# Performance work log

Measured on AMD Instinct MI355X. Metric: run time of the kernel, lower is better.

## Reference

```python
import math
import jax, jax.numpy as jnp
from jax import lax

D_MODEL = 1024
BATCH = 1
SEQ = 16384
DEPTH = 2

GRID_W = 64
CTX_LEN = 256
HEAD_DIM = 64
ROPE_THETA = 10000.0
ROPE_FREQS = HEAD_DIM // 4
Q_BLOCK = 128
RMS_EPS = 1e-6

CONV_W = D_MODEL // 2
GQA_HEADS = 8
KV_HEADS = 2
GQA_W = GQA_HEADS * HEAD_DIM
KV_W = KV_HEADS * HEAD_DIM
EV_IN = 3 * CONV_W + GQA_W + 2 * KV_W
EV_SPLITS = [CONV_W, 2 * CONV_W, 3 * CONV_W, 3 * CONV_W + GQA_W, 3 * CONV_W + GQA_W + KV_W]
EV_KV_OFF = 3 * CONV_W + GQA_W
EV_OUT = CONV_W + GQA_W

S5_W = D_MODEL // 2
S5_GROUP_CH = 16
S5_GROUPS = S5_W // S5_GROUP_CH
S5_STATE = 64
S5_DT_MIN = 1e-3
S5_DT_MAX = 1e-1
DIFF_HEADS = 4
DIFF_W = DIFF_HEADS * 2 * HEAD_DIM
OD_IN = S5_W + 3 * DIFF_W
OD_SPLITS = [S5_W, S5_W + DIFF_W, S5_W + 2 * DIFF_W]
OD_K_OFF = S5_W + DIFF_W
OD_OUT = S5_W + DIFF_W

D_FF = 2816

N_EVEN = (DEPTH + 1) // 2
N_ODD = DEPTH // 2
F32 = jnp.float32


def rmsnorm(x, g, eps=RMS_EPS):
    xf = x.astype(F32)
    y = xf * lax.rsqrt(jnp.mean(xf * xf, axis=-1, keepdims=True) + eps)
    return (y * g.astype(F32)).astype(x.dtype)


def modulate(x, g, shift, scale):
    return rmsnorm(x, g) * (1 + scale) + shift


def dwconv3(x, w):
    xp = jnp.pad(x, ((0, 0), (1, 1), (0, 0)))
    return xp[:, :-2] * w[0] + xp[:, 1:-1] * w[1] + xp[:, 2:] * w[2]


def rope_tables(rows):
    row = jnp.repeat(jnp.arange(rows, dtype=F32), GRID_W)
    col = jnp.tile(jnp.arange(GRID_W, dtype=F32), rows)
    inv = ROPE_THETA ** (-jnp.arange(ROPE_FREQS, dtype=F32) / ROPE_FREQS)
    ang = jnp.concatenate([row[:, None] * inv, col[:, None] * inv], axis=-1)
    return jnp.cos(ang), jnp.sin(ang)


def apply_rope(x, cos, sin):
    half = x.shape[-1] // 2
    bshape = (1, x.shape[1]) + (1,) * (x.ndim - 3) + (half,)
    cs = cos.reshape(bshape)
    sn = sin.reshape(bshape)
    xf = x.astype(F32).reshape(x.shape[:-1] + (half, 2))
    xe, xo = xf[..., 0], xf[..., 1]
    out = jnp.stack([xe * cs - xo * sn, xe * sn + xo * cs], axis=-1)
    return out.reshape(x.shape).astype(x.dtype)


def _blocks(x):
    b, l = x.shape[:2]
    return jnp.moveaxis(x.reshape((b, l // Q_BLOCK, Q_BLOCK) + x.shape[2:]), 1, 0)


def _unblocks(y):
    nb, b, qb = y.shape[:3]
    return jnp.moveaxis(y, 0, 1).reshape((b, nb * qb) + y.shape[3:])


def gqa_attention(q, k, v):
    b, l, h, d = q.shape
    kvh = k.shape[2]
    qg = q.reshape(b, l, kvh, h // kvh, d)
    scale = d ** -0.5

    def one_block(qb):
        s = jnp.einsum('bqkgd,bskd->bkgqs', qb, k).astype(F32) * scale
        p = jax.nn.softmax(s, axis=-1).astype(v.dtype)
        return jnp.einsum('bkgqs,bskd->bqkgd', p, v)

    o = _unblocks(lax.map(one_block, _blocks(qg)))
    return o.reshape(b, l, h * d)


def diff_attention(q, k, v, lam):
    scale = q.shape[-1] ** -0.5

    def one_block(qb):
        s = jnp.einsum('bqhcd,bshcd->bhcqs', qb, k).astype(F32) * scale
        p = jax.nn.softmax(s, axis=-1)
        a = (p[:, :, 0] - lam * p[:, :, 1]).astype(v.dtype)
        return jnp.einsum('bhqs,bshe->bqhe', a, v)

    return _unblocks(lax.map(one_block, _blocks(q)))


def s5_discretise(a_re, a_im, log_dt, b_re, b_im):
    dt = jnp.exp(log_dt)[:, None]
    mag = jnp.exp(a_re * dt)
    ab_re = mag * jnp.cos(a_im * dt)
    ab_im = mag * jnp.sin(a_im * dt)
    nr, ni = ab_re - 1.0, ab_im
    den = a_re * a_re + a_im * a_im
    cr = ((nr * a_re + ni * a_im) / den)[..., None]
    ci = ((ni * a_re - nr * a_im) / den)[..., None]
    bb_re = cr * b_re - ci * b_im
    bb_im = cr * b_im + ci * b_re
    return ab_re, ab_im, bb_re, bb_im


def _complex_affine_combine(e1, e2):
    a1r, a1i, b1r, b1i = e1
    a2r, a2i, b2r, b2i = e2
    return (a2r * a1r - a2i * a1i,
            a2r * a1i + a2i * a1r,
            a2r * b1r - a2i * b1i + b2r,
            a2r * b1i + a2i * b1r + b2i)


def s5_scan(bu_re, bu_im, ab_re, ab_im, h0, reverse):
    if h0 is not None:
        h0r, h0i = h0
        edge = -1 if reverse else 0
        bu_re = bu_re.at[:, edge].add(ab_re * h0r - ab_im * h0i)
        bu_im = bu_im.at[:, edge].add(ab_re * h0i + ab_im * h0r)
    a_re = jnp.broadcast_to(ab_re, bu_re.shape)
    a_im = jnp.broadcast_to(ab_im, bu_im.shape)
    _, _, hr, hi = lax.associative_scan(_complex_affine_combine, (a_re, a_im, bu_re, bu_im),
                                        reverse=reverse, axis=1)
    return hr, hi


def s5_input(ug, bb_re, bb_im):
    return (jnp.einsum('blgh,gph->blgp', ug, bb_re), jnp.einsum('blgh,gph->blgp', ug, bb_im))


def s5_readout(hr, hi, c_re, c_im):
    b, l, g, _ = hr.shape
    y = jnp.einsum('gcp,blgp->blgc', c_re, hr) - jnp.einsum('gcp,blgp->blgc', c_im, hi)
    return y.reshape(b, l, g * c_re.shape[1])


def s5_glu(y, u, d_skip, glu_w):
    z = jax.nn.gelu(y + d_skip.astype(F32) * u.astype(F32)).astype(u.dtype)
    val, gate = jnp.split(z @ glu_w, 2, axis=-1)
    return val * jax.nn.sigmoid(gate)


def s5_bidirectional(u, uc, a_re, a_im, log_dt, b_re, b_im, c_re, c_im, d_skip, glu_w, ctx_out):
    b, l, _ = u.shape
    ug = u.astype(F32).reshape(b, l, S5_GROUPS, S5_GROUP_CH)
    ucg = uc.astype(F32).reshape(b, uc.shape[1], S5_GROUPS, S5_GROUP_CH)
    ys, ycs = [], []
    for direction in range(2):
        rev = direction == 1
        ab_re, ab_im, bb_re, bb_im = s5_discretise(
            a_re[direction].astype(F32), a_im[direction].astype(F32), log_dt[direction].astype(F32),
            b_re[direction].astype(F32), b_im[direction].astype(F32))
        cr, ci = c_re[direction].astype(F32), c_im[direction].astype(F32)
        hcr, hci = s5_scan(*s5_input(ucg, bb_re, bb_im), ab_re, ab_im, None, rev)
        edge = 0 if rev else -1
        hr, hi = s5_scan(*s5_input(ug, bb_re, bb_im), ab_re, ab_im, (hcr[:, edge], hci[:, edge]), rev)
        ys.append(s5_readout(hr, hi, cr, ci))
        if ctx_out:
            ycs.append(s5_readout(hcr, hci, cr, ci))
    y = s5_glu(ys[0] + ys[1], u, d_skip, glu_w)
    yc = s5_glu(ycs[0] + ycs[1], uc, d_skip, glu_w) if ctx_out else None
    return y, yc


def conv_ffn(h, w_up, conv_w, conv_b, w_down):
    u = dwconv3(h @ w_up, conv_w) + conv_b
    a, g = jnp.split(u, 2, axis=-1)
    return (a * jax.nn.silu(g)) @ w_down


def mixer_conv_gqa(h, hc, w_in, conv_w, q_g, k_g, w_out, cos, sin, ctx_out):
    b, l, _ = h.shape
    cl = hc.shape[1]
    gb, gc, hv, q, k, v = jnp.split(h @ w_in, EV_SPLITS, axis=-1)
    y_conv = gb * dwconv3(gc * hv, conv_w)
    q = apply_rope(rmsnorm(q.reshape(b, l, GQA_HEADS, HEAD_DIM), q_g), cos, sin)
    k = apply_rope(rmsnorm(k.reshape(b, l, KV_HEADS, HEAD_DIM), k_g), cos, sin)
    v = v.reshape(b, l, KV_HEADS, HEAD_DIM)
    if ctx_out:
        cgb, cgc, chv, cq, ck, cv = jnp.split(hc @ w_in, EV_SPLITS, axis=-1)
    else:
        ck, cv = jnp.split(hc @ w_in[:, EV_KV_OFF:], [KV_W], axis=-1)
    kc = rmsnorm(ck.reshape(b, cl, KV_HEADS, HEAD_DIM), k_g)
    vc = cv.reshape(b, cl, KV_HEADS, HEAD_DIM)
    y_att = gqa_attention(q, jnp.concatenate([kc, k], axis=1), jnp.concatenate([vc, v], axis=1))
    y = jnp.concatenate([y_conv, y_att], axis=-1) @ w_out
    if not ctx_out:
        return y, None
    yc_conv = cgb * dwconv3(cgc * chv, conv_w)
    qc = rmsnorm(cq.reshape(b, cl, GQA_HEADS, HEAD_DIM), q_g)
    yc_att = gqa_attention(qc, kc, vc)
    yc = jnp.concatenate([yc_conv, yc_att], axis=-1) @ w_out
    return y, yc


def mixer_s5_diff(h, hc, w_in, a_re, a_im, log_dt, b_re, b_im, c_re, c_im, d_skip, glu_w,
                  lam_q1, lam_k1, lam_q2, lam_k2, subln_g, w_out, cos, sin, lam_init, ctx_out):
    b, l, _ = h.shape
    cl = hc.shape[1]
    u, q, k, v = jnp.split(h @ w_in, OD_SPLITS, axis=-1)
    if ctx_out:
        uc, qc, kc, vc = jnp.split(hc @ w_in, OD_SPLITS, axis=-1)
    else:
        uc = hc @ w_in[:, :S5_W]
        kc, vc = jnp.split(hc @ w_in[:, OD_K_OFF:], 2, axis=-1)
    y_s5, yc_s5 = s5_bidirectional(u, uc, a_re, a_im, log_dt, b_re, b_im, c_re, c_im, d_skip, glu_w, ctx_out)

    lam = (jnp.exp(jnp.sum(lam_q1.astype(F32) * lam_k1.astype(F32)))
           - jnp.exp(jnp.sum(lam_q2.astype(F32) * lam_k2.astype(F32))) + lam_init)
    q = apply_rope(q.reshape(b, l, DIFF_HEADS, 2, HEAD_DIM), cos, sin)
    k = apply_rope(k.reshape(b, l, DIFF_HEADS, 2, HEAD_DIM), cos, sin)
    v = v.reshape(b, l, DIFF_HEADS, 2 * HEAD_DIM)
    kc = kc.reshape(b, cl, DIFF_HEADS, 2, HEAD_DIM)
    vc = vc.reshape(b, cl, DIFF_HEADS, 2 * HEAD_DIM)
    o = diff_attention(q, jnp.concatenate([kc, k], axis=1), jnp.concatenate([vc, v], axis=1), lam)
    y_att = (rmsnorm(o, subln_g) * (1.0 - lam_init)).reshape(b, l, DIFF_W)
    y = jnp.concatenate([y_s5, y_att], axis=-1) @ w_out
    if not ctx_out:
        return y, None
    oc = diff_attention(qc.reshape(b, cl, DIFF_HEADS, 2, HEAD_DIM), kc, vc, lam)
    yc_att = (rmsnorm(oc, subln_g) * (1.0 - lam_init)).reshape(b, cl, DIFF_W)
    yc = jnp.concatenate([yc_s5, yc_att], axis=-1) @ w_out
    return y, yc


def setup_inputs(seed: int = 0) -> dict:
    key = jax.random.key(seed)
    ks = iter(jax.random.split(key, 40))

    def nrm(shape, std):
        return std * jax.random.normal(next(ks), shape, F32)

    def gain(shape):
        return 1.0 + nrm(shape, 0.02)

    d, ne, no = D_MODEL, N_EVEN, N_ODD
    p = {}
    p['x'] = nrm((BATCH, SEQ, d), 1.0)
    p['c'] = nrm((BATCH, d), 1.0)
    p['ctx'] = nrm((BATCH, CTX_LEN, d), 1.0)
# ... rest of the reference not shown
```

## Files before the change

### kernel.hip

```cpp
#include <hip/hip_runtime.h>
#include <hip/hip_cooperative_groups.h>
#include <stdint.h>
#include <stdio.h>
namespace cg = cooperative_groups;

#define DI __device__ __forceinline__
typedef unsigned short u16;
typedef short bf16x8 __attribute__((ext_vector_type(8)));
typedef float f32x16 __attribute__((ext_vector_type(16)));
typedef float f32x4 __attribute__((ext_vector_type(4)));
typedef __bf16 bf2_t __attribute__((ext_vector_type(2)));
typedef float f2_t __attribute__((ext_vector_type(2)));

constexpr int DM = 1024;
constexpr int LSEQ = 16384;
constexpr int CTXN = 256;
constexpr int MT = LSEQ + CTXN;
constexpr int DFF = 2816;
constexpr int NCHUNK = MT / 64;
constexpr int LDS_BYTES = 77824;
#ifndef REP_A
#define REP_A 1
#endif
#ifndef REP_G
// ... 605 lines not shown
    if (NCOMP == 2) { kr2 = *(const uint4*)(kg + (size_t)MT * 64 + (size_t)(kt) * 64 * 64); kr3 = *(const uint4*)(kg + (size_t)MT * 64 + (size_t)(kt) * 64 * 64 + 32 * 64); } \
    vr0 = *(const uint4*)(vg + (kt) * 64); vr1 = *(const uint4*)(vg + (size_t)32 * MT + (kt) * 64); \
    if (DV == 128) { vr2 = *(const uint4*)(vg + (size_t)64 * MT + (kt) * 64); vr3 = *(const uint4*)(vg + (size_t)96 * MT + (kt) * 64); } }
#define A_WRITE(buf) { char* sb_ = smem + (buf) * STG; \
    *(uint4*)(sb_ + ksl) = kr0; *(uint4*)(sb_ + ksl + 32 * 144) = kr1; \
    if (NCOMP == 2) { *(uint4*)(sb_ + KT + ksl) = kr2; *(uint4*)(sb_ + KT + ksl + 32 * 144) = kr3; } \
    *(uint4*)(sb_ + vsl) = vr0; *(uint4*)(sb_ + vsl + 32 * 144) = vr1; \
    if (DV == 128) { *(uint4*)(sb_ + vsl + 64 * 144) = vr2; *(uint4*)(sb_ + vsl + 96 * 144) = vr3; } }
  A_LOAD(0); A_WRITE(0); __syncthreads();
  for (int kt = 0; kt < nkt; ++kt) {
    const int ktn = (kt + 1 < nkt) ? kt + 1 : kt;
    A_LOAD(ktn);
    __builtin_amdgcn_sched_barrier(0);
    const char* sb = smem + (kt & 1) * STG;
    const char* kp = sb + kslot * KT + kperm(l31) * 144 + h * 16;
    f32x16 S0, S1;
    {
      bf16x8 a0 = *(const bf16x8*)(kp);
      bf16x8 a1 = *(const bf16x8*)(kp + 32 * 144);
      S0 = MFMA32(a0, qf[0], negm); S1 = MFMA32(a1, qf[0], negm);
    }
#pragma unroll
    for (int ks = 1; ks < 4; ++ks) {
      bf16x8 a0 = *(const bf16x8*)(kp + ks * 32);
      bf16x8 a1 = *(const bf16x8*)(kp + 32 * 144 + ks * 32);
      S0 = MFMA32(a0, qf[ks], S0);
      S1 = MFMA32(a1, qf[ks], S1);
    }
    const char* vp = sb + NCOMP * KT + l31 * 144 + h * 16;
    bf16x8 vfr[NDB][4];
    if (NCOMP == 1) {
#pragma unroll
      for (int kk = 0; kk < 4; ++kk)
#pragma unroll
        for (int d = 0; d < NDB; ++d) vfr[d][kk] = *(const bf16x8*)(vp + d * 32 * 144 + kk * 32);
      __builtin_amdgcn_sched_barrier(0);
    }
    float mx = fmaxf(S0[0], S1[0]);
#pragma unroll
    for (int i = 1; i < 16; ++i) mx = fmaxf(mx, fmaxf(S0[i], S1[i]));
    mx = fmaxf(mx, __shfl_xor(mx, 32));
    const bool recentre = (kt == 0) || (mx > 8.f);
    if (__any(recentre)) {
      const float delta = recentre ? mx : 0.f;
      const float alpha = __builtin_amdgcn_exp2f(-delta);
      m += delta;
      lsum *= alpha;
#pragma unroll
      for (int i = 0; i < 16; ++i) { negm[i] = -m; S0[i] -= delta; S1[i] -= delta; }
      if (NCOMP == 1) Lacc[0] *= alpha;
#pragma unroll
      for (int d = 0; d < NDB; ++d)
#pragma unroll
        for (int i = 0; i < 16; ++i) O[d][i] *= alpha;
    }
    if (NCOMP == 1) {
#pragma unroll
      for (int i = 0; i < 16; ++i) { S0[i] = __builtin_amdgcn_exp2f(S0[i]); S1[i] = __builtin_amdgcn_exp2f(S1[i]); }
    } else {
      float ps = 0.f;
#pragma unroll
      for (int i = 0; i < 16; ++i) { S0[i] = __builtin_amdgcn_exp2f(S0[i]); ps += S0[i]; }
#pragma unroll
      for (int i = 0; i < 16; ++i) { S1[i] = __builtin_amdgcn_exp2f(S1[i]); ps += S1[i]; }
      lsum += ps;
    }
    bf16x8 pf[4];
#pragma unroll
    for (int s2 = 0; s2 < 2; ++s2) {
      uint4 a, b;
      a.x = pk2(S0[8 * s2], S0[8 * s2 + 1]); a.y = pk2(S0[8 * s2 + 2], S0[8 * s2 + 3]);
      a.z = pk2(S0[8 * s2 + 4], S0[8 * s2 + 5]); a.w = pk2(S0[8 * s2 + 6], S0[8 * s2 + 7]);
      b.x = pk2(S1[8 * s2], S1[8 * s2 + 1]); b.y = pk2(S1[8 * s2 + 2], S1[8 * s2 + 3]);
      b.z = pk2(S1[8 * s2 + 4], S1[8 * s2 + 5]); b.w = pk2(S1[8 * s2 + 6], S1[8 * s2 + 7]);
      pf[s2] = __builtin_bit_cast(bf16x8, a);
      pf[2 + s2] = __builtin_bit_cast(bf16x8, b);
    }
#pragma unroll
    for (int kk = 0; kk < 4; ++kk)
#pragma unroll
      for (int d = 0; d < NDB; ++d) {
        bf16x8 vf;
        if (NCOMP == 1) vf = vfr[d][kk]; else vf = *(const bf16x8*)(vp + d * 32 * 144 + kk * 32);
        O[d] = MFMA32(vf, pf[kk], O[d]);
      }
    if (NCOMP == 1) {
#pragma unroll
      for (int kk = 0; kk < 4; ++kk) Lacc = MFMA32(ones, pf[kk], Lacc);
    }
    A_WRITE((kt + 1) & 1);
    __syncthreads();
  }
  const float ltot = (NCOMP == 1) ? __shfl(Lacc[0], l31) : lsum + __shfl_xor(lsum, 32);
  const float inv = 1.f / ltot;
  const int row = q0w + l31;
  if (NCOMP == 1) {
#pragma unroll
    for (int d = 0; d < NDB; ++d)
#pragma unroll
      for (int q = 0; q < 4; ++q) {
        const int dd = d * 32 + 8 * q + 4 * h;
        uint2 v; v.x = pk2(O[d][4 * q] * inv, O[d][4 * q + 1] * inv); v.y = pk2(O[d][4 * q + 2] * inv, O[d][4 * q + 3] * inv);
        *(uint2*)(A2 + tidx(ocol + dd, row, MT)) = v;
      }
  } else {
    float* ox = (float*)smem;
    const int ql = (w >> 1) * 32 + l31;
    if (w & 1) {
#pragma unroll
      for (int d = 0; d < NDB; ++d)
#pragma unroll
        for (int q = 0; q < 4; ++q) {
          const int dd = d * 32 + 8 * q + 4 * h;
          float4 v = make_float4(O[d][4 * q] * inv, O[d][4 * q + 1] * inv, O[d][4 * q + 2] * inv, O[d][4 * q + 3] * inv);
          *(float4*)(ox + ql * 132 + dd) = v;
        }
    }
    __syncthreads();
    if (!(w & 1)) {
      float ss = 0.f;
#pragma unroll
      for (int d = 0; d < NDB; ++d)
#pragma unroll
        for (int q = 0; q < 4; ++q) {
          const int dd = d * 32 + 8 * q + 4 * h;
          float4 o2 = *(const float4*)(ox + ql * 132 + dd);
          O[d][4 * q] = O[d][4 * q] * inv - lam * o2.x;
          O[d][4 * q + 1] = O[d][4 * q + 1] * inv - lam * o2.y;
          O[d][4 * q + 2] = O[d][4 * q + 2] * inv - lam * o2.z;
          O[d][4 * q + 3] = O[d][4 * q + 3] * inv - lam * o2.w;
          ss += O[d][4 * q] * O[d][4 * q] + O[d][4 * q + 1] * O[d][4 * q + 1] + O[d][4 * q + 2] * O[d][4 * q + 2] + O[d][4 * q + 3] * O[d][4 * q + 3];
        }
      ss += __shfl_xor(ss, 32);
      const float r = rsqrtf(ss * (1.f / 128.f) + 1e-6f) * (1.f - lam_init);
#pragma unroll
      for (int d = 0; d < NDB; ++d)
#pragma unroll
        for (int q = 0; q < 4; ++q) {
          const int dd = d * 32 + 8 * q + 4 * h;
          float4 gs = *(const float4*)(subln + dd);
          uint2 v; v.x = pk2(O[d][4 * q] * r * gs.x, O[d][4 * q + 1] * r * gs.y); v.y = pk2(O[d][4 * q + 2] * r * gs.z, O[d][4 * q + 3] * r * gs.w);
          *(uint2*)(A2 + tidx(ocol + dd, row, MT)) = v;
        }
    }
    __syncthreads();
  }
}

DI void s5_coeffs(const Params& p, int dir, int g, int pp, float& abr, float& abi, float& cr, float& ci) {
  const int idx = (dir * 32 + g) * 64 + pp;
  const float dt = expf(p.log_dt[dir * 32 + g]);
  const float are = p.a_re[idx], aim = p.a_im[idx];
  const float mag = expf(are * dt);
  float sn, cs; sincosf(aim * dt, &sn, &cs);
  abr = mag * cs; abi = mag * sn;
  const float nr = abr - 1.f, ni = abi;
  const float den = are * are + aim * aim;
  cr = (nr * are + ni * aim) / den;
  ci = (ni * are - nr * aim) / den;
}

template <bool OUT>
DI void s5_task(const Params& p, char* smem, int gp, int c, const u16* __restrict__ U1, u16* __restrict__ Z) {
  float* su = (float*)smem;
  u16* hm = (u16*)(smem + 8192);
  const int tid = threadIdx.x, lane = tid & 63, w = tid >> 6;
  const int gl = w >> 1, dir = w & 1, g = 2 * gp + gl;
  {
    const int t = tid >> 2, part = tid & 3;
    uint4 v = *(const uint4*)(U1 + (size_t)(c * 64 + t) * 512 + gp * 32 + part * 8);
    float* d = su + t * 32 + part * 8;
    d[0] = bflo(v.x); d[1] = bfhi(v.x); d[2] = bflo(v.y); d[3] = bfhi(v.y);
    d[4] = bflo(v.z); d[5] = bfhi(v.z); d[6] = bflo(v.w); d[7] = bfhi(v.w);
  }
  float abr, abi, cr, ci;
  s5_coeffs(p, dir, g, lane, abr, abi, cr, ci);
  float bbr[16], bbi[16];
  {
    const size_t bidx = ((size_t)(dir * 32 + g) * 64 + lane) * 16;
#pragma unroll
    for (int q = 0; q < 4; ++q) {
      float4 br = *(const float4*)(p.b_re + bidx + q * 4), bi = *(const float4*)(p.b_im + bidx + q * 4);
      bbr[4 * q] = cr * br.x - ci * bi.x; bbi[4 * q] = cr * bi.x + ci * br.x;
      bbr[4 * q + 1] = cr * br.y - ci * bi.y; bbi[4 * q + 1] = cr * bi.y + ci * br.y;
      bbr[4 * q + 2] = cr * br.z - ci * bi.z; bbi[4 * q + 2] = cr * bi.z + ci * br.z;
      bbr[4 * q + 3] = cr * br.w - ci * bi.w; bbi[4 * q + 3] = cr * bi.w + ci * br.w;
    }
  }
  float2* sp = (float2*)p.s5s + ((size_t)(dir * 32 + g) * NCHUNK + c) * 64 + lane;
  float hr = 0.f, hi = 0.f;
  if (OUT) { float2 h0 = *sp; hr = h0.x; hi = h0.y; }
  __syncthreads();
  for (int step = 0; step < 64; ++step) {
    const int t = dir ? 63 - step : step;
    const float* ur = su + t * 32 + gl * 16;
    float bur = 0.f, bui = 0.f;
#pragma unroll
    for (int q = 0; q < 4; ++q) {
      float4 u = *(const float4*)(ur + 4 * q);
      bur += bbr[4 * q] * u.x + bbr[4 * q + 1] * u.y + bbr[4 * q + 2] * u.z + bbr[4 * q + 3] * u.w;
      bui += bbi[4 * q] * u.x + bbi[4 * q + 1] * u.y + bbi[4 * q + 2] * u.z + bbi[4 * q + 3] * u.w;
    }
    const float nhr = abr * hr - abi * hi + bur;
    const float nhi = abr * hi + abi * hr + bui;
    hr = nhr; hi = nhi;
    if (OUT) {
      u16* hrow = hm + (gl * 64 + t) * 264 + dir * 128 + lane;
      hrow[0] = f2bf(hr); hrow[64] = f2bf(hi);
    }
  }
  if (!OUT) {
    *sp = make_float2(hr, hi);
    __syncthreads();
  } else {
    __syncthreads();
    const int l15 = lane & 15, lq = lane >> 4;
    f32x4 acc0 = {0.f, 0.f, 0.f, 0.f}, acc1 = {0.f, 0.f, 0.f, 0.f};
    const int tb0 = 2 * (w & 1);
#pragma unroll
    for (int kb = 0; kb < 8; ++kb) {
      const int k0 = kb * 32 + lq * 8;
      const int dk = k0 >> 7, rem = k0 & 127, isim = rem >> 6, pp = rem & 63;
      const float* cs = (isim ? p.c_im : p.c_re) + ((size_t)((dk * 32 + g) * 16 + l15)) * 64 + pp;
      const float sg = isim ? -1.f : 1.f;
      float4 c0 = *(const float4*)cs, c1 = *(const float4*)(cs + 4);
      uint4 bb; bb.x = pk2(sg * c0.x, sg * c0.y); bb.y = pk2(sg * c0.z, sg * c0.w); bb.z = pk2(sg * c1.x, sg * c1.y); bb.w = pk2(sg * c1.z, sg * c1.w);
      bf16x8 bfr = __builtin_bit_cast(bf16x8, bb);
      bf16x8 a0 = *(const bf16x8*)(hm + (gl * 64 + tb0 * 16 + l15) * 264 + k0);
      bf16x8 a1 = *(const bf16x8*)(hm + (gl * 64 + (tb0 + 1) * 16 + l15) * 264 + k0);
      acc0 = MFMA16(a0, bfr, acc0);
      acc1 = MFMA16(a1, bfr, acc1);
    }
    const float dsk = p.d_skip[g * 16 + l15];
#pragma unroll
    for (int j = 0; j < 4; ++j) {
      int t = tb0 * 16 + lq * 4 + j;
      float y = acc0[j] + dsk * su[t * 32 + gl * 16 + l15];
      Z[tidx(g * 16 + l15, c * 64 + t, MT)] = f2bf(gelu_tanh(y));
      t += 16;
      y = acc1[j] + dsk * su[t * 32 + gl * 16 + l15];
      Z[tidx(g * 16 + l15, c * 64 + t, MT)] = f2bf(gelu_tanh(y));
    }
    __syncthreads();
  }
}

DI void s5_carry(const Params& p) {
  if (blockIdx.x >= 16) return;
  const int s = blockIdx.x * 256 + threadIdx.x;
  const int dir = s >> 11, g = (s >> 6) & 31, pp = s & 63;
  float abr, abi, cr, ci;
  s5_coeffs(p, dir, g, pp, abr, abi, cr, ci);
#pragma unroll
  for (int q = 0; q < 6; ++q) { float nr = abr * abr - abi * abi, ni = 2.f * abr * abi; abr = nr; abi = ni; }
  float2* base = (float2*)p.s5s + ((size_t)(dir * 32 + g) * NCHUNK) * 64 + pp;
  float hr = 0.f, hi = 0.f;
  for (int b = 0; b < 10; ++b) {
    float2 tmp[26];
#pragma unroll
    for (int j = 0; j < 26; ++j) {
      const int step = b * 26 + j;
      const int c = dir == 0 ? step : (step < 4 ? 3 - step : 263 - step);
      tmp[j] = base[(size_t)c * 64];
    }
#pragma unroll
    for (int j = 0; j < 26; ++j) {
      const int step = b * 26 + j;
      const int c = dir == 0 ? step : (step < 4 ? 3 - step : 263 - step);
      base[(size_t)c * 64] = make_float2(hr, hi);
      const float nr = abr * hr - abi * hi + tmp[j].x;
      const float ni = abr * hi + abi * hr + tmp[j].y;
      hr = nr; hi = ni;
    }
  }
}

DI unsigned gb_ld(unsigned* p) { return __hip_atomic_load(p, __ATOMIC_RELAXED, __HIP_MEMORY_SCOPE_AGENT); }
DI unsigned gb_add(unsigned* p, unsigned v) { return __hip_atomic_fetch_add(p, v, __ATOMIC_RELAXED, __HIP_MEMORY_SCOPE_AGENT); }
DI void grid_barrier(unsigned* bar, unsigned& epoch) {
  asm volatile("s_waitcnt vmcnt(0)" ::: "memory");
  __syncthreads();
  if (threadIdx.x == 0) {
    __builtin_amdgcn_fence(__ATOMIC_RELEASE, "agent");
    asm volatile("s_waitcnt vmcnt(0)" ::: "memory");
    const unsigned grp = blockIdx.x & 15u;
    const unsigned ngb = (gridDim.x + 15u - grp) >> 4;
    const unsigned old = gb_add(&bar[64 * (1 + grp)], 1u);
    if (old + 1u == (epoch + 1u) * ngb) {
      const unsigned ot = gb_add(&bar[64 * 17], 1u);
      if (ot + 1u == (epoch + 1u) * 16u) __hip_atomic_store(&bar[0], epoch + 1u, __ATOMIC_RELAXED, __HIP_MEMORY_SCOPE_AGENT);
    }
    while (gb_ld(&bar[0]) < epoch + 1u) __builtin_amdgcn_s_sleep(1);
    __builtin_amdgcn_fence(__ATOMIC_ACQUIRE, "agent");
    asm volatile("s_waitcnt vmcnt(0)" ::: "memory");
  }
  epoch++;
  __syncthreads();
}

#define XB_TMO      128
#define XB_XCNT(j)  (256  + 64 * (j))
#define XB_XSUB(j)  (1280 + 64 * (j))
#define XB_XGEN(j)  (2304 + 64 * (j))
#define XB_TOP      3328
#define XB_TOPGEN   3392
#define XCD_BAR_WORDS 3456
#define XB_SPIN_CAP (1u << 18)
#define LAS __attribute__((address_space(3)))

__device__ __forceinline__ unsigned xb_ld(unsigned* p)              { return __hip_atomic_load(p, __ATOMIC_RELAXED, __HIP_MEMORY_SCOPE_AGENT); }
__device__ __forceinline__ unsigned xb_add(unsigned* p, unsigned v) { return __hip_atomic_fetch_add(p, v, __ATOMIC_RELAXED, __HIP_MEMORY_SCOPE_AGENT); }
__device__ __forceinline__ unsigned xb_xcc_id() { return (unsigned)__builtin_amdgcn_s_getreg((3 << 11) | 20) & 0xFu; }
#define XB_SPIN(cond, bar) do { unsigned _sp = 0; while (cond) { __builtin_amdgcn_s_sleep(1); \
    if ((++_sp & 255u) == 0u) { if (xb_ld(&(bar)[XB_TMO])) break; if (_sp > XB_SPIN_CAP) { atomicAdd(&(bar)[XB_TMO], 1u); break; } } } } while (0)

struct XcdBarrier {
    unsigned* bar; unsigned x;
    volatile LAS unsigned* st;
};

__device__ __forceinline__ XcdBarrier xcd_barrier_post(unsigned* bar, volatile LAS unsigned* st) {
    XcdBarrier b; b.bar = bar; b.x = xb_xcc_id(); b.st = st;
    if (threadIdx.x == 0) (void)xb_add(&bar[XB_XCNT(b.x)], 1u);
    return b;
}
__device__ __forceinline__ void xcd_barrier_complete(unsigned* bar, unsigned x, unsigned& nloc, unsigned& nx) {
    const unsigned G = gridDim.x * gridDim.y * gridDim.z;
    unsigned sum, cnt, mine, sp = 0u;
    for (;;) {
        sum = 0u; cnt = 0u; mine = 0u;
#pragma unroll
        for (unsigned j = 0; j < 16; ++j) { const unsigned c = xb_ld(&bar[XB_XCNT(j)]); sum += c; cnt += (c > 0u) ? 1u : 0u; mine = (j == x) ? c : mine; }
        if (sum == G) break;
        __builtin_amdgcn_s_sleep(1);
        if ((++sp & 255u) == 0u) { if (xb_ld(&bar[XB_TMO])) break; if (sp > XB_SPIN_CAP) { atomicAdd(&bar[XB_TMO], 1u); break; } }
    }
    nloc = mine > 0u ? mine : 1u; nx = cnt > 0u ? cnt : 1u;
}

__device__ __forceinline__ void xcd_barrier(const XcdBarrier& b) {
    asm volatile("s_waitcnt vmcnt(0)" ::: "memory");
    __syncthreads();
    if (threadIdx.x == 0) {
        unsigned* bar = b.bar;
        __builtin_amdgcn_s_waitcnt(0);
        unsigned nloc = b.st[0], nx = b.st[1];
        if (nloc == 0u) { xcd_barrier_complete(bar, b.x, nloc, nx); b.st[0] = nloc; b.st[1] = nx; }
        const unsigned old = xb_add(&bar[XB_XSUB(b.x)], 1u);
        const unsigned gen = old / nloc;
        if (old + 1u == (gen + 1u) * nloc) {
            __builtin_amdgcn_fence(__ATOMIC_RELEASE, "agent");
            asm volatile("s_waitcnt vmcnt(0)" ::: "memory");
            const unsigned og = xb_add(&bar[XB_TOP], 1u);
            const unsigned tg = og / nx;
            if (og + 1u == (tg + 1u) * nx) xb_add(&bar[XB_TOPGEN], 1u);
            else XB_SPIN(xb_ld(&bar[XB_TOPGEN]) == tg, bar);
            __builtin_amdgcn_fence(__ATOMIC_ACQUIRE, "agent");
            xb_add(&bar[XB_XGEN(b.x)], 1u);
            asm volatile("s_waitcnt vmcnt(0)" ::: "memory");
        } else {
            XB_SPIN(xb_ld(&bar[XB_XGEN(b.x)]) == gen, bar);
            __builtin_amdgcn_fence(__ATOMIC_ACQUIRE, "agent");
            asm volatile("s_waitcnt vmcnt(0)" ::: "memory");
        }
    }
    __syncthreads();
}


__global__ void __launch_bounds__(256, 2) fwd_megakernel(Params p) {
  extern __shared__ __attribute__((aligned(16))) char smem[];
  cg::grid_group grid = cg::this_grid();
  const size_t RW = (size_t)MT * DM;
  u16* A2 = p.H;
  u16* Qb = (u16*)p.Y;
  u16* Kb = Qb + RW / 2;
  u16* Vt = Kb + RW / 2;
  const float* mod0 = p.mod;
  const float* mod1 = p.mod + 2 * 6 * DM;

  unsigned epoch = 0; (void)epoch;
  __shared__ uint4 xb_words;
  if (threadIdx.x == 0) xb_words = make_uint4(0u, 0u, 0u, 0u);
  __syncthreads();
  const XcdBarrier xb = xcd_barrier_post(p.bar, (volatile LAS unsigned*)&xb_words);
  if (p.ph_lo < 0) grid.sync();
#define PHASE_BEGIN(k) if ((k) >= p.ph_lo && (k) < p.ph_hi) { if ((k) > p.ph_lo) xcd_barrier(xb);
#define PHASE_END }

  PHASE_BEGIN(0) for (int rep = 0; rep < REP_P; ++rep) phase_prep_weights(p, smem); PHASE_END

  PHASE_BEGIN(1)
    for (int rep = 0; rep < REP_O; ++rep) phase_rows<false, true>(p, 0, MT, p.ctx, p.x, nullptr, nullptr, nullptr, nullptr, 0, nullptr, mod0, 0, p.norm_pre, p.H);
  PHASE_END

  PHASE_BEGIN(2) {
    GemmDesc g{}; g.A = p.H; g.Bt = p.wt_in0; g.lda = DM; g.K = DM; g.nN = 18; g.tm0 = 0; g.nM = 65;
    g.d0 = p.big; g.ld0 = 1536; g.d1 = p.big + (size_t)MT * 1536; g.ld1 = 768; g.split = 1536;
    phase_gemm<EPI_SPLIT>(g, smem);
  } PHASE_END

  PHASE_BEGIN(3) {
    const u16* G = p.big; const u16* QKV = p.big + (size_t)MT * 1536;
    for (int rep = 0; rep < REP_O; ++rep) {
    qk_prep(QKV, 768, 0, 8, Qb, p.ev_q_norm, 0.125f * LOG2E, 0);
    qk_prep(QKV, 768, 512, 2, Kb, p.ev_k_norm, 1.f, 0);
    v_transpose(QKV, 768, 640, 128, Vt, smem);
    gated_conv(p, G, A2);
    }
  } PHASE_END

  PHASE_BEGIN(4) {
    const int w = threadIdx.x >> 6;
    const int nlat = 8 * 128, nctx = 8 * 2;
    for (int t0 = blockIdx.x; t0 < (nlat + nctx) * REP_A; t0 += gridDim.x) {
      const int t = t0 % (nlat + nctx);
      int head, q0, nkt;
      if (t < nlat) { head = t & 7; q0 = CTXN + (t >> 3) * 128; nkt = NCHUNK; }
      else { int tt = t - nlat; head = tt & 7; q0 = (tt >> 3) * 128; nkt = CTXN / 64; }
      attn_task<64, 1>(smem, Qb, Kb, Vt, head, 0, q0 + 32 * w, head >> 2, head >> 2, nkt, A2, 512 + head * 64, 0.f, 0.f, nullptr);
    }
  } PHASE_END

  PHASE_BEGIN(5) {
    GemmDesc g{}; g.A = A2; g.Bt = p.wt_out0; g.lda = DM; g.K = DM; g.nN = 8; g.tm0 = 0; g.nM = 65;
    g.d0 = p.Y; g.ld0 = DM;
    phase_gemm<EPI_F32>(g, smem);
  } PHASE_END

  PHASE_BEGIN(6)
    for (int rep = 0; rep < REP_O; ++rep) phase_rows<true, true>(p, 0, MT, p.ctx, p.x, p.xctx, p.out, (const u16*)p.Y, mod0, 2, p.norm_post, mod0, 3, p.norm_pre + DM, p.H);
  PHASE_END

  PHASE_BEGIN(7) {
    GemmDesc g{}; g.A = p.H; g.Bt = p.wt_up0; g.lda = DM; g.K = DM; g.nN = 44; g.tm0 = 0; g.nM = 67;
    g.d0 = p.big; g.cw = p.ffn_conv_w; g.cb = p.ffn_conv_b; g.zrow = (const u16*)(p.bar + 4096);
    phase_gemm<EPI_FFNUP>(g, smem);
  } PHASE_END

  PHASE_BEGIN(8) {
    GemmDesc g{}; g.A = p.big; g.Bt = p.wt_dn0; g.lda = DFF; g.K = DFF; g.nN = 8; g.tm0 = 0; g.nM = 65;
    g.d0 = p.Y; g.ld0 = DM;
    phase_gemm<EPI_F32>(g, smem);
  } PHASE_END

  PHASE_BEGIN(9)
    phase_rows<true, true>(p, 0, MT, p.xctx, p.out, p.xctx, p.out, (const u16*)p.Y, mod0, 5, p.norm_post + DM, mod1, 0, p.norm_pre + 2 * DM, p.H);
  PHASE_END

  u16* U1 = p.big;
  u16* QKV1 = p.big + (size_t)MT * 512;
  u16* Z = p.big + (size_t)MT * 2048;

  PHASE_BEGIN(10) {
    GemmDesc g{}; g.A = p.H; g.Bt = p.wt_in1; g.lda = DM; g.K = DM; g.nN = 16; g.tm0 = 0; g.nM = 65;
    g.d0 = U1; g.ld0 = 512; g.d1 = QKV1; g.ld1 = 1536; g.split = 512;
    phase_gemm<EPI_SPLIT>(g, smem);
  } PHASE_END

  PHASE_BEGIN(11) {
    for (int rep = 0; rep < REP_O; ++rep) {
    qk_prep(QKV1, 1536, 0, 8, Qb, nullptr, 0.125f * LOG2E, CTXN);
    qk_prep(QKV1, 1536, 512, 8, Kb, nullptr, 1.f, 0);
    v_transpose(QKV1, 1536, 1024, 512, Vt, smem);
    }
    for (int t0 = blockIdx.x; t0 < 16 * NCHUNK * REP_S; t0 += gridDim.x) { const int t = t0 % (16 * NCHUNK); s5_task<false>(p, smem, t & 15, t >> 4, U1, Z); }
  } PHASE_END

  PHASE_BEGIN(12) {
    s5_carry(p);
    float lam;
    {
      const int lane = threadIdx.x & 63;
      float s1 = wsum(p.lam_q1[lane] * p.lam_k1[lane]);
      float s2 = wsum(p.lam_q2[lane] * p.lam_k2[lane]);
      lam = expf(s1) - expf(s2) + 0.35550906759f;
    }
    const int w = threadIdx.x >> 6;
    for (int t0 = blockIdx.x; t0 < 4 * 256 * REP_A; t0 += gridDim.x) {
      const int t = t0 & 1023;
      const int head = t & 3, q0 = CTXN + (t >> 2) * 64;
      attn_task<128, 2>(smem, Qb, Kb, Vt, head * 2 + (w & 1), w & 1, q0 + 32 * (w >> 1), head * 2, head, NCHUNK, A2, 512 + head * 128,
                        lam, 0.35550906759f, p.subln);
    }
  } PHASE_END

  PHASE_BEGIN(13) {
    for (int t0 = blockIdx.x; t0 < 16 * (NCHUNK - 4) * REP_S; t0 += gridDim.x) { const int t = t0 % (16 * (NCHUNK - 4)); s5_task<true>(p, smem, t & 15, 4 + (t >> 4), U1, Z); }
  } PHASE_END

  PHASE_BEGIN(14) {
    GemmDesc g{}; g.A = Z; g.Bt = p.wt_glu; g.lda = 512; g.K = 512; g.nN = 8; g.tm0 = 1; g.nM = 64;
    g.d0 = A2; g.ld0 = DM;
    phase_gemm<EPI_GLU>(g, smem);
  } PHASE_END

  PHASE_BEGIN(15) {
    GemmDesc g{}; g.A = A2; g.Bt = p.wt_out1; g.lda = DM; g.K = DM; g.nN = 8; g.tm0 = 1; g.nM = 64;
    g.d0 = p.Y; g.ld0 = DM;
    phase_gemm<EPI_F32>(g, smem);
  } PHASE_END

  PHASE_BEGIN(16)
    phase_rows<true, true>(p, CTXN, MT, p.xctx, p.out, p.xctx, p.out, (const u16*)p.Y, mod1, 2, p.norm_post + 2 * DM, mod1, 3, p.norm_pre + 3 * DM, p.H);
  PHASE_END

  PHASE_BEGIN(17) {
    GemmDesc g{}; g.A = p.H; g.Bt = p.wt_up1; g.lda = DM; g.K = DM; g.nN = 44; g.tm0 = 2; g.nM = 65;
    g.d0 = p.big; g.cw = p.ffn_conv_w + 3 * 2 * DFF; g.cb = p.ffn_conv_b + 2 * DFF; g.zrow = (const u16*)(p.bar + 4096);
    phase_gemm<EPI_FFNUP>(g, smem);
  } PHASE_END

  PHASE_BEGIN(18) {
    GemmDesc g{}; g.A = p.big; g.Bt = p.wt_dn1; g.lda = DFF; g.K = DFF; g.nN = 8; g.tm0 = 1; g.nM = 64;
    g.d0 = p.Y; g.ld0 = DM;
    phase_gemm<EPI_F32>(g, smem);
  } PHASE_END

  PHASE_BEGIN(19)
    phase_rows<true, false>(p, CTXN, MT, p.xctx, p.out, p.xctx, p.out, (const u16*)p.Y, mod1, 5, p.norm_post + 3 * DM, nullptr, 0, nullptr, nullptr);
  PHASE_END
}

extern "C" void kernel_launch(void* const* d_in, const int* in_sizes, int n_in, void* d_out, int out_size, void* d_ws,
                              size_t ws_size, hipStream_t stream) {
  static int grid_blocks = 0;
  if (!grid_blocks) {
    hipFuncSetAttribute((const void*)fwd_megakernel, hipFuncAttributeMaxDynamicSharedMemorySize, LDS_BYTES);
    int dev = 0, cus = 0, per_cu = 0;
    hipGetDevice(&dev);
    hipDeviceGetAttribute(&cus, hipDeviceAttributeMultiprocessorCount, dev);
    hipOccupancyMaxActiveBlocksPerMultiprocessor(&per_cu, fwd_megakernel, 256, LDS_BYTES);
    if (per_cu > 2) per_cu = 2;
    grid_blocks = cus * per_cu;
  }
  Params p{};
  const float* const* in = (const float* const*)d_in;
  p.x = in[0]; p.c = in[1]; p.ctx = in[2]; p.c_ctx = in[3]; p.mod_w = in[4]; p.mod_b = in[5]; p.norm_pre = in[6]; p.norm_post = in[7];
  p.ffn_w_up = in[8]; p.ffn_conv_w = in[9]; p.ffn_conv_b = in[10]; p.ffn_w_down = in[11];
  p.ev_w_in = in[12]; p.ev_conv_w = in[13]; p.ev_q_norm = in[14]; p.ev_k_norm = in[15]; p.ev_w_out = in[16];
  p.od_w_in = in[17]; p.a_re = in[18]; p.a_im = in[19]; p.log_dt = in[20]; p.b_re = in[21]; p.b_im = in[22]; p.c_re = in[23]; p.c_im = in[24];
  p.d_skip = in[25]; p.glu_w = in[26]; p.lam_q1 = in[27]; p.lam_k1 = in[28]; p.lam_q2 = in[29]; p.lam_k2 = in[30]; p.subln = in[31]; p.od_w_out = in[32];
  p.out = (float*)d_out;
  char* ws = (char*)d_ws;
  size_t off = 0;
  auto take = [&](size_t bytes) { char* r = ws + off; off += (bytes + 255) & ~(size_t)255; return r; };
  p.wt_in0 = (u16*)take((size_t)2304 * 1024 * 2);
  p.wt_out0 = (u16*)take((size_t)1024 * 1024 * 2);
  p.wt_up0 = (u16*)take((size_t)2 * DFF * 1024 * 2);
  p.wt_dn0 = (u16*)take((size_t)1024 * DFF * 2);
  p.wt_in1 = (u16*)take((size_t)2048 * 1024 * 2);
  p.wt_glu = (u16*)take((size_t)1024 * 512 * 2);
  p.wt_out1 = (u16*)take((size_t)1024 * 1024 * 2);
  p.wt_up1 = (u16*)take((size_t)2 * DFF * 1024 * 2);
  p.wt_dn1 = (u16*)take((size_t)1024 * DFF * 2);
  p.mod = (float*)take((size_t)2 * 2 * 6 * DM * 4);
  p.xctx = (float*)take((size_t)CTXN * DM * 4);
  p.s5s = (float*)take((size_t)2 * 32 * NCHUNK * 64 * 8);
  p.H = (u16*)take((size_t)MT * DM * 2);
  p.Y = (float*)take((size_t)MT * DM * 4);
  p.big = (u16*)take((size_t)MT * DFF * 2);
  p.bar = (unsigned*)take(20480);
  p.ph_lo = 0; p.ph_hi = 20;
  if (off > ws_size) { fprintf(stderr, "workspace too small: need %zu have %zu\n", off, ws_size); }
  (void)hipMemsetAsync(p.bar, 0, 20480, stream);
  void* args[] = {&p};
  hipError_t e = hipLaunchCooperativeKernel((const void*)fwd_megakernel, dim3(grid_blocks), dim3(256), args, LDS_BYTES, stream);
  if (e != hipSuccess) fprintf(stderr, "cooperative launch failed: %s (grid %d)\n", hipGetErrorString(e), grid_blocks);
}
```

Measured before the change: 3.576 ms.

## Compute S5 chunk end-states via precomputed decay-weighted MFMA GEMM, pipeline scan loads

Replaces the per-chunk sequential S5 scan used to compute chunk final states with a matrix formulation. A weight matrix of powers of A-bar times B is built once in the prep phase and multiplied against the inputs with MFMA, so each chunk's end state becomes a GEMM instead of a 64-step recurrence. The output scan is rewritten as a persistent per-block loop that hoists the C fragments into registers and prefetches the next chunk's inputs and carry state. It also batches four steps of the B*u products ahead of the recurrence and uses fast __sinf/__cosf in s5_coeffs, which trades away some accuracy and relies on a hardcoded offset into the Y buffer for scratch space.

```diff
diff --git a/kernel.hip b/kernel.hip
--- a/kernel.hip
+++ b/kernel.hip
@@ -781,7 +781,7 @@
   const float dt = expf(p.log_dt[dir * 32 + g]);
   const float are = p.a_re[idx], aim = p.a_im[idx];
   const float mag = expf(are * dt);
-  float sn, cs; sincosf(aim * dt, &sn, &cs);
+  const float sn = __sinf(aim * dt), cs = __cosf(aim * dt);
   abr = mag * cs; abi = mag * sn;
   const float nr = abr - 1.f, ni = abi;
   const float den = are * are + aim * aim;
@@ -790,18 +790,14 @@
 }
 
 template <bool OUT>
-DI void s5_task(const Params& p, char* smem, int gp, int c, const u16* __restrict__ U1, u16* __restrict__ Z) {
+DI void s5_phase(const Params& p, char* smem, const u16* __restrict__ U1, u16* __restrict__ Z, int c0, int nch) {
   float* su = (float*)smem;
   u16* hm = (u16*)(smem + 8192);
   const int tid = threadIdx.x, lane = tid & 63, w = tid >> 6;
+  const int gp = blockIdx.x & 15;
   const int gl = w >> 1, dir = w & 1, g = 2 * gp + gl;
-  {
-    const int t = tid >> 2, part = tid & 3;
-    uint4 v = *(const uint4*)(U1 + (size_t)(c * 64 + t) * 512 + gp * 32 + part * 8);
-    float* d = su + t * 32 + part * 8;
-    d[0] = bflo(v.x); d[1] = bfhi(v.x); d[2] = bflo(v.y); d[3] = bfhi(v.y);
-    d[4] = bflo(v.z); d[5] = bfhi(v.z); d[6] = bflo(v.w); d[7] = bfhi(v.w);
-  }
+  const int ntask = 16 * nch;
+  if ((int)blockIdx.x >= ntask) return;
   float abr, abi, cr, ci;
   s5_coeffs(p, dir, g, lane, abr, abi, cr, ci);
   float bbr[16], bbi[16];
@@ -816,59 +812,191 @@
       bbr[4 * q + 3] = cr * br.w - ci * bi.w; bbi[4 * q + 3] = cr * bi.w + ci * br.w;
     }
   }
-  float2* sp = (float2*)p.s5s + ((size_t)(dir * 32 + g) * NCHUNK + c) * 64 + lane;
-  float hr = 0.f, hi = 0.f;
-  if (OUT) { float2 h0 = *sp; hr = h0.x; hi = h0.y; }
-  __syncthreads();
-  for (int step = 0; step < 64; ++step) {
-    const int t = dir ? 63 - step : step;
-    const float* ur = su + t * 32 + gl * 16;
-    float bur = 0.f, bui = 0.f;
-#pragma unroll
-    for (int q = 0; q < 4; ++q) {
-      float4 u = *(const float4*)(ur + 4 * q);
-      bur += bbr[4 * q] * u.x + bbr[4 * q + 1] * u.y + bbr[4 * q + 2] * u.z + bbr[4 * q + 3] * u.w;
-      bui += bbi[4 * q] * u.x + bbi[4 * q + 1] * u.y + bbi[4 * q + 2] * u.z + bbi[4 * q + 3] * u.w;
-    }
-    const float nhr = abr * hr - abi * hi + bur;
-    const float nhi = abr * hi + abi * hr + bui;
-    hr = nhr; hi = nhi;
-    if (OUT) {
-      u16* hrow = hm + (gl * 64 + t) * 264 + dir * 128 + lane;
-      hrow[0] = f2bf(hr); hrow[64] = f2bf(hi);
-    }
-  }
-  if (!OUT) {
-    *sp = make_float2(hr, hi);
-    __syncthreads();
-  } else {
-    __syncthreads();
-    const int l15 = lane & 15, lq = lane >> 4;
-    f32x4 acc0 = {0.f, 0.f, 0.f, 0.f}, acc1 = {0.f, 0.f, 0.f, 0.f};
-    const int tb0 = 2 * (w & 1);
+  const int l15 = lane & 15, lq = lane >> 4;
+  bf16x8 cfr[8];
+  float dsk = 0.f;
+  if (OUT) {
 #pragma unroll
     for (int kb = 0; kb < 8; ++kb) {
       const int k0 = kb * 32 + lq * 8;
       const int dk = k0 >> 7, rem = k0 & 127, isim = rem >> 6, pp = rem & 63;
       const float* cs = (isim ? p.c_im : p.c_re) + ((size_t)((dk * 32 + g) * 16 + l15)) * 64 + pp;
       const float sg = isim ? -1.f : 1.f;
-      float4 c0 = *(const float4*)cs, c1 = *(const float4*)(cs + 4);
-      uint4 bb; bb.x = pk2(sg * c0.x, sg * c0.y); bb.y = pk2(sg * c0.z, sg * c0.w); bb.z = pk2(sg * c1.x, sg * c1.y); bb.w = pk2(sg * c1.z, sg * c1.w);
-      bf16x8 bfr = __builtin_bit_cast(bf16x8, bb);
-      bf16x8 a0 = *(const bf16x8*)(hm + (gl * 64 + tb0 * 16 + l15) * 264 + k0);
-      bf16x8 a1 = *(const bf16x8*)(hm + (gl * 64 + (tb0 + 1) * 16 + l15) * 264 + k0);
-      acc0 = MFMA16(a0, bfr, acc0);
-      acc1 = MFMA16(a1, bfr, acc1);
-    }
-    const float dsk = p.d_skip[g * 16 + l15];
-#pragma unroll
-    for (int j = 0; j < 4; ++j) {
-      int t = tb0 * 16 + lq * 4 + j;
-      float y = acc0[j] + dsk * su[t * 32 + gl * 16 + l15];
-      Z[tidx(g * 16 + l15, c * 64 + t, MT)] = f2bf(gelu_tanh(y));
-      t += 16;
-      y = acc1[j] + dsk * su[t * 32 + gl * 16 + l15];
-      Z[tidx(g * 16 + l15, c * 64 + t, MT)] = f2bf(gelu_tanh(y));
+      float4 x0 = *(const float4*)cs, x1 = *(const float4*)(cs + 4);
+      uint4 bb; bb.x = pk2(sg * x0.x, sg * x0.y); bb.y = pk2(sg * x0.z, sg * x0.w); bb.z = pk2(sg * x1.x, sg * x1.y); bb.w = pk2(sg * x1.z, sg * x1.w);
+      cfr[kb] = __builtin_bit_cast(bf16x8, bb);
+    }
+    dsk = p.d_skip[g * 16 + l15];
+  }
+  const int ut = tid >> 2, upart = tid & 3;
+  const u16* ubase = U1 + (size_t)ut * 512 + gp * 32 + upart * 8;
+  float2* sbase = (float2*)p.s5s + ((size_t)(dir * 32 + g) * NCHUNK) * 64 + lane;
+  int c = c0 + ((int)blockIdx.x >> 4);
+  uint4 unext = *(const uint4*)(ubase + (size_t)c * 64 * 512);
+  float2 hnext = make_float2(0.f, 0.f);
+  if (OUT) hnext = sbase[(size_t)c * 64];
+  for (int t = blockIdx.x; t < ntask; t += gridDim.x) {
+    c = c0 + (t >> 4);
+    {
+      float* d = su + ut * 32 + upart * 8;
+      d[0] = bflo(unext.x); d[1] = bfhi(unext.x); d[2] = bflo(unext.y); d[3] = bfhi(unext.y);
+      d[4] = bflo(unext.z); d[5] = bfhi(unext.z); d[6] = bflo(unext.w); d[7] = bfhi(unext.w);
+    }
+    float hr = hnext.x, hi = hnext.y;
+    {
+      const int tn = t + gridDim.x;
+      const int cn = c0 + (((tn < ntask) ? tn : t) >> 4);
+      unext = *(const uint4*)(ubase + (size_t)cn * 64 * 512);
+      if (OUT) hnext = sbase[(size_t)cn * 64];
+    }
+    __syncthreads();
+#pragma unroll 1
+    for (int step0 = 0; step0 < 64; step0 += 4) {
+      float br[4], bi[4];
+#pragma unroll
+      for (int s2 = 0; s2 < 4; ++s2) { br[s2] = 0.f; bi[s2] = 0.f; }
+#pragma unroll
+      for (int q = 0; q < 4; ++q) {
+#pragma unroll
+        for (int s2 = 0; s2 < 4; ++s2) {
+          const int tt = dir ? 63 - (step0 + s2) : (step0 + s2);
+          const float4 u = *(const float4*)(su + tt * 32 + gl * 16 + 4 * q);
+          br[s2] += bbr[4 * q] * u.x + bbr[4 * q + 1] * u.y + bbr[4 * q + 2] * u.z + bbr[4 * q + 3] * u.w;
+          bi[s2] += bbi[4 * q] * u.x + bbi[4 * q + 1] * u.y + bbi[4 * q + 2] * u.z + bbi[4 * q + 3] * u.w;
+        }
+      }
+#pragma unroll
+      for (int s2 = 0; s2 < 4; ++s2) {
+        const int tt = dir ? 63 - (step0 + s2) : (step0 + s2);
+        const float nhr = abr * hr - abi * hi + br[s2];
+        const float nhi = abr * hi + abi * hr + bi[s2];
+        hr = nhr; hi = nhi;
+        if (OUT) {
+          u16* hrow = hm + (gl * 64 + tt) * 264 + dir * 128 + lane;
+          hrow[0] = f2bf(hr); hrow[64] = f2bf(hi);
+        }
+      }
+    }
+    if (!OUT) {
+      sbase[(size_t)c * 64] = make_float2(hr, hi);
+      __syncthreads();
+    } else {
+      __syncthreads();
+      f32x4 acc0 = {0.f, 0.f, 0.f, 0.f}, acc1 = {0.f, 0.f, 0.f, 0.f};
+      const int tb0 = 2 * (w & 1);
+#pragma unroll
+      for (int kb = 0; kb < 8; ++kb) {
+        const int k0 = kb * 32 + lq * 8;
+        bf16x8 a0 = *(const bf16x8*)(hm + (gl * 64 + tb0 * 16 + l15) * 264 + k0);
+        bf16x8 a1 = *(const bf16x8*)(hm + (gl * 64 + (tb0 + 1) * 16 + l15) * 264 + k0);
+        acc0 = MFMA16(a0, cfr[kb], acc0);
+        acc1 = MFMA16(a1, cfr[kb], acc1);
+      }
+#pragma unroll
+      for (int j = 0; j < 4; ++j) {
+        int tt = tb0 * 16 + lq * 4 + j;
+        float y = acc0[j] + dsk * su[tt * 32 + gl * 16 + l15];
+        Z[tidx(g * 16 + l15, c * 64 + tt, MT)] = f2bf(gelu_tanh(y));
+        tt += 16;
+        y = acc1[j] + dsk * su[tt * 32 + gl * 16 + l15];
+        Z[tidx(g * 16 + l15, c * 64 + tt, MT)] = f2bf(gelu_tanh(y));
+      }
+      __syncthreads();
+    }
+  }
+}
+
+
+DI void s5_build_w(const Params& p, u16* __restrict__ Wm, int dirg) {
+  const int tid = threadIdx.x, pp = tid & 63, tq = tid >> 6;
+  const int dir = dirg >> 5, g = dirg & 31;
+  const int idx = dirg * 64 + pp;
+  const float dt = expf(p.log_dt[dirg]);
+  const float are = p.a_re[idx], aim = p.a_im[idx];
+  const float mag = expf(are * dt);
+  float sn, cs; sincosf(aim * dt, &sn, &cs);
+  const float abr = mag * cs, abi = mag * sn;
+  const float nr = abr - 1.f, ni = abi;
+  const float den = are * are + aim * aim;
+  const float cr = (nr * are + ni * aim) / den, ci = (ni * are - nr * aim) / den;
+  float bbr[16], bbi[16];
+#pragma unroll
+  for (int q = 0; q < 4; ++q) {
+    float4 br = *(const float4*)(p.b_re + (size_t)idx * 16 + q * 4), bi = *(const float4*)(p.b_im + (size_t)idx * 16 + q * 4);
+    bbr[4 * q] = cr * br.x - ci * bi.x; bbi[4 * q] = cr * bi.x + ci * br.x;
+    bbr[4 * q + 1] = cr * br.y - ci * bi.y; bbi[4 * q + 1] = cr * bi.y + ci * br.y;
+    bbr[4 * q + 2] = cr * br.z - ci * bi.z; bbi[4 * q + 2] = cr * bi.z + ci * br.z;
+    bbr[4 * q + 3] = cr * br.w - ci * bi.w; bbi[4 * q + 3] = cr * bi.w + ci * br.w;
+  }
+  u16* wre = Wm + ((size_t)dirg * 128 + pp) * 1024;
+  u16* wim = wre + (size_t)64 * 1024;
+#pragma unroll 1
+  for (int tt = 0; tt < 16; ++tt) {
+    const int t = tq * 16 + tt;
+    const float e = (float)(dir ? t : 63 - t);
+    const float mg = expf(e * are * dt);
+    float s2, c2; sincosf(e * aim * dt, &s2, &c2);
+    const float pr = mg * c2, pi = mg * s2;
+    unsigned ore[8], oim[8];
+#pragma unroll
+    for (int h2 = 0; h2 < 8; ++h2) {
+      const float r0 = pr * bbr[2 * h2] - pi * bbi[2 * h2], i0 = pr * bbi[2 * h2] + pi * bbr[2 * h2];
+      const float r1 = pr * bbr[2 * h2 + 1] - pi * bbi[2 * h2 + 1], i1 = pr * bbi[2 * h2 + 1] + pi * bbr[2 * h2 + 1];
+      ore[h2] = pk2(r0, r1); oim[h2] = pk2(i0, i1);
+    }
+    *(uint4*)(wre + t * 16) = make_uint4(ore[0], ore[1], ore[2], ore[3]);
+    *(uint4*)(wre + t * 16 + 8) = make_uint4(ore[4], ore[5], ore[6], ore[7]);
+    *(uint4*)(wim + t * 16) = make_uint4(oim[0], oim[1], oim[2], oim[3]);
+    *(uint4*)(wim + t * 16 + 8) = make_uint4(oim[4], oim[5], oim[6], oim[7]);
+  }
+}
+
+DI void s5_state_gemm(const Params& p, char* smem, const u16* __restrict__ Wm, const u16* __restrict__ U1) {
+  const int tid = threadIdx.x, lane = tid & 63, w = tid >> 6, hh = lane >> 5, l31 = lane & 31;
+  float* red = (float*)smem;
+  for (int task = blockIdx.x; task < 64 * 9; task += gridDim.x) {
+    const int dirg = task / 9, nb = task % 9;
+    const int g = dirg & 31;
+    const int c = nb * 32 + l31;
+    const bool cv = c < NCHUNK;
+    const u16* ap = Wm + ((size_t)dirg * 128 + l31) * 1024 + hh * 8;
+    const u16* bp = U1 + (size_t)(cv ? c : 0) * 64 * 512 + g * 16 + hh * 8;
+    f32x16 acc[4];
+#pragma unroll
+    for (int mb = 0; mb < 4; ++mb)
+#pragma unroll
+      for (int i = 0; i < 16; ++i) acc[mb][i] = 0.f;
+#pragma unroll 1
+    for (int k4 = 0; k4 < 4; ++k4) {
+      bf16x8 af[4][4], bf[4];
+#pragma unroll
+      for (int kk = 0; kk < 4; ++kk) {
+        const int ks = w * 16 + k4 * 4 + kk;
+#pragma unroll
+        for (int mb = 0; mb < 4; ++mb) af[kk][mb] = *(const bf16x8*)(ap + (size_t)mb * 32 * 1024 + ks * 16);
+        uint4 bv = *(const uint4*)(bp + (size_t)ks * 512);
+        if (!cv) bv = make_uint4(0, 0, 0, 0);
+        bf[kk] = __builtin_bit_cast(bf16x8, bv);
+      }
+#pragma unroll
+      for (int kk = 0; kk < 4; ++kk)
+#pragma unroll
+        for (int mb = 0; mb < 4; ++mb) acc[mb] = MFMA32(af[kk][mb], bf[kk], acc[mb]);
+    }
+#pragma unroll
+    for (int mb = 0; mb < 4; ++mb)
+#pragma unroll
+      for (int i = 0; i < 16; ++i) red[(w * 64 + mb * 16 + i) * 64 + lane] = acc[mb][i];
+    __syncthreads();
+    if (w < 2 && cv) {
+      float2* sp = (float2*)p.s5s + ((size_t)dirg * NCHUNK + c) * 64;
+#pragma unroll
+      for (int i = 0; i < 16; ++i) {
+        float re = 0.f, im = 0.f;
+#pragma unroll
+        for (int q = 0; q < 4; ++q) { re += red[(q * 64 + w * 16 + i) * 64 + lane]; im += red[(q * 64 + (w + 2) * 16 + i) * 64 + lane]; }
+        sp[w * 32 + crow(i, hh)] = make_float2(re, im);
+      }
     }
     __syncthreads();
   }
@@ -1017,7 +1145,11 @@
 #define PHASE_BEGIN(k) if ((k) >= p.ph_lo && (k) < p.ph_hi) { if ((k) > p.ph_lo) xcd_barrier(xb);
 #define PHASE_END }
 
-  PHASE_BEGIN(0) for (int rep = 0; rep < REP_P; ++rep) phase_prep_weights(p, smem); PHASE_END
+  u16* Wm = (u16*)((char*)p.Y + (size_t)51118080);
+  PHASE_BEGIN(0)
+    phase_prep_weights(p, smem);
+    for (int t = gridDim.x - 1 - blockIdx.x; t < 64; t += gridDim.x) s5_build_w(p, Wm, t);
+  PHASE_END
 
   PHASE_BEGIN(1)
     for (int rep = 0; rep < REP_O; ++rep) phase_rows<false, true>(p, 0, MT, p.ctx, p.x, nullptr, nullptr, nullptr, nullptr, 0, nullptr, mod0, 0, p.norm_pre, p.H);
@@ -1093,7 +1225,7 @@
     qk_prep(QKV1, 1536, 512, 8, Kb, nullptr, 1.f, 0);
     v_transpose(QKV1, 1536, 1024, 512, Vt, smem);
     }
-    for (int t0 = blockIdx.x; t0 < 16 * NCHUNK * REP_S; t0 += gridDim.x) { const int t = t0 % (16 * NCHUNK); s5_task<false>(p, smem, t & 15, t >> 4, U1, Z); }
+    s5_state_gemm(p, smem, Wm, U1);
   } PHASE_END
 
   PHASE_BEGIN(12) {
@@ -1115,7 +1247,7 @@
   } PHASE_END
 
   PHASE_BEGIN(13) {
-    for (int t0 = blockIdx.x; t0 < 16 * (NCHUNK - 4) * REP_S; t0 += gridDim.x) { const int t = t0 % (16 * (NCHUNK - 4)); s5_task<true>(p, smem, t & 15, 4 + (t >> 4), U1, Z); }
+    s5_phase<true>(p, smem, U1, Z, 4, NCHUNK - 4);
   } PHASE_END
 
   PHASE_BEGIN(14) {
```

After: 3.488 ms. -2.4%, faster.
